# Optimization experiments

Measured on AMD Instinct MI355X. Metric: run time of the kernel, lower is better.

The kernel has to match this reference:

```python
"""One inference step of a 1-layer hybrid decoder trunk (Hymba-style parallel head groups).

Each layer: RMSNorm -> ONE combined input projection whose columns are partitioned between
  (A) a Mamba-2 SSD head group (32 heads x 64, 4 B/C groups, state 128, width-4 causal conv on x/B/C,
      per-token-exact chunked scan, D skip, SiLU z-gate + gated RMSNorm), and
  (B) a short gated convolution group (LFM2 style: y = B * conv3(C * h), times a SiLU gate path, RMSNorm),
concatenated -> ONE output projection -> residual add. Final RMSNorm. 16 learned meta tokens are
prepended to prompt sequences (their own leading partial chunk) and dropped from y_prompt.

Inputs:
  x_prompt (BATCH, SEQ, D_MODEL), x_sample (DEC_BATCH, DEC_SEQ, D_MODEL)
  state_ssm        (DEPTH, DEC_BATCH, SSD_HEADS, SSD_HEADDIM, SSD_STATE)  SSD recurrent state
  state_ssd_conv   (DEPTH, DEC_BATCH, SSD_CONV-1, D_XBC)  last 3 pre-conv x/B/C rows
  state_short_conv (DEPTH, DEC_BATCH, SC_CONV-1, D_SC)    last 2 pre-conv (C*h) rows
  weights (stacked over DEPTH).
Output tuple:
  (y_prompt (BATCH, SEQ, D_MODEL), y_sample (DEC_BATCH, DEC_SEQ, D_MODEL),
   ssm_prompt (DEPTH, BATCH, H, P, N), ssd_conv_prompt (DEPTH, BATCH, 3, D_XBC), short_conv_prompt (DEPTH, BATCH, 2, D_SC),
   ssm_sample (DEPTH, DEC_BATCH, H, P, N), ssd_conv_sample (DEPTH, DEC_BATCH, 3, D_XBC), short_conv_sample (DEPTH, DEC_BATCH, 2, D_SC))
"""
import math, functools
import jax, jax.numpy as jnp
from jax import lax

D_MODEL = 2048
BATCH = 4
SEQ = 2048
DEPTH = 1
DEC_BATCH = 128
DEC_SEQ = 1

N_META = 16
D_SSD = D_MODEL
SSD_HEADDIM = 64
SSD_HEADS = D_SSD // SSD_HEADDIM
SSD_GROUPS = 4
SSD_STATE = 128
SSD_CONV = 4
D_SC = D_MODEL
SC_CONV = 3
CHUNK = 128
EPS = 1e-5
D_GN = SSD_GROUPS * SSD_STATE
D_XBC = D_SSD + 2 * D_GN
D_MIX = D_SSD + D_SC
SPLITS = (D_SSD, D_SSD + D_XBC, D_SSD + D_XBC + SSD_HEADS,
          D_SSD + D_XBC + SSD_HEADS + D_SC, D_SSD + D_XBC + SSD_HEADS + 2 * D_SC,
          D_SSD + D_XBC + SSD_HEADS + 3 * D_SC)
D_IN_PROJ = D_SSD + D_XBC + SSD_HEADS + 4 * D_SC


def rmsnorm(x, g):
    xf = x.astype(jnp.float32)
    y = xf * lax.rsqrt(jnp.mean(xf * xf, axis=-1, keepdims=True) + EPS)
    return (y * g.astype(jnp.float32)).astype(x.dtype)


def causal_dwconv(x_full, w):
    k = w.shape[0]
    t = x_full.shape[1] - k + 1
    out = x_full[:, 0:t] * w[0]
    for i in range(1, k):
        out = out + x_full[:, i:i + t] * w[i]
    return out


def ssd_chunked(x, dt, a, bm, cm):
    b, L = x.shape[0], x.shape[1]
    nc = L // CHUNK
    r = SSD_HEADS // SSD_GROUPS
    xf = x.astype(jnp.float32).reshape(b, nc, CHUNK, SSD_GROUPS, r, SSD_HEADDIM)
    dtf = dt.reshape(b, nc, CHUNK, SSD_GROUPS, r)
    bf = bm.astype(jnp.float32).reshape(b, nc, CHUNK, SSD_GROUPS, SSD_STATE)
    cf = cm.astype(jnp.float32).reshape(b, nc, CHUNK, SSD_GROUPS, SSD_STATE)
    a_cs = jnp.cumsum(dtf * a.reshape(SSD_GROUPS, r), axis=2)
    xdt = xf * dtf[..., None]
    seg = a_cs[:, :, :, None] - a_cs[:, :, None]
    causal = jnp.tril(jnp.ones((CHUNK, CHUNK), dtype=bool))[:, :, None, None]
    decay = jnp.exp(jnp.where(causal, seg, -jnp.inf))
    cb = jnp.einsum('bclgn,bcsgn->bclsg', cf, bf)
    m = cb[..., None] * decay
    y_diag = jnp.einsum('bclsgr,bcsgrp->bclgrp', m, xdt)
    decay_end = jnp.exp(a_cs[:, :, -1:] - a_cs)
    states = jnp.einsum('bclgn,bclgr,bclgrp->bcgrpn', bf, decay_end, xdt)
    chunk_decay = jnp.exp(a_cs[:, :, -1])

    def step(s, inp):
        st, dc = inp
        return s * dc[..., None, None] + st, s

    s0 = jnp.zeros((b, SSD_GROUPS, r, SSD_HEADDIM, SSD_STATE), jnp.float32)
    s_fin, s_prev = lax.scan(step, s0, (jnp.moveaxis(states, 1, 0), jnp.moveaxis(chunk_decay, 1, 0)))
    s_prev = jnp.moveaxis(s_prev, 0, 1)
    y_off = jnp.einsum('bclgn,bcgrpn,bclgr->bclgrp', cf, s_prev, jnp.exp(a_cs))
    y = (y_diag + y_off).reshape(b, L, SSD_HEADS, SSD_HEADDIM)
    return y, s_fin.reshape(b, SSD_HEADS, SSD_HEADDIM, SSD_STATE)


def ssd_recurrent(x, dt, a, bm, cm, s0):
    b = x.shape[0]
    r = SSD_HEADS // SSD_GROUPS
    ar = a.reshape(SSD_GROUPS, r)

    def step(s, inp):
        xt, dtt, bt, ct = inp
        xt = xt.astype(jnp.float32).reshape(b, SSD_GROUPS, r, SSD_HEADDIM)
        dtt = dtt.reshape(b, SSD_GROUPS, r)
        s = s * jnp.exp(dtt * ar)[..., None, None] + jnp.einsum('bgrp,bgn->bgrpn', xt * dtt[..., None], bt.astype(jnp.float32))
        yt = jnp.einsum('bgrpn,bgn->bgrp', s, ct.astype(jnp.float32))
        return s, yt.reshape(b, SSD_HEADS, SSD_HEADDIM)

    s_init = s0.astype(jnp.float32).reshape(b, SSD_GROUPS, r, SSD_HEADDIM, SSD_STATE)
    xs_t = (jnp.moveaxis(x, 1, 0), jnp.moveaxis(dt, 1, 0), jnp.moveaxis(bm, 1, 0), jnp.moveaxis(cm, 1, 0))
    s_fin, ys = lax.scan(step, s_init, xs_t)
    return jnp.moveaxis(ys, 0, 1), s_fin.reshape(b, SSD_HEADS, SSD_HEADDIM, SSD_STATE)


def _mixer_layer(u, ssd_buf, sc_buf, ssm_state, norm_w, w_in, conv_ssd_w, conv_ssd_b, dt_bias, a_log,
                 d_skip, ssd_norm_w, conv_sc_w, sc_norm_w, w_out):
    b, t = u.shape[0], u.shape[1]
    hn = rmsnorm(u, norm_w)
    z_ssd, xbc, dt_raw, z_sc, b_sc, c_sc, h_sc = jnp.split(hn @ w_in, SPLITS, axis=-1)
    xbc_full = jnp.concatenate([ssd_buf.astype(xbc.dtype), xbc], axis=1)
    xbc_c = jax.nn.silu(causal_dwconv(xbc_full, conv_ssd_w) + conv_ssd_b)
    new_ssd_buf = xbc_full[:, -(SSD_CONV - 1):]
    xs = xbc_c[..., :D_SSD].reshape(b, t, SSD_HEADS, SSD_HEADDIM)
    bm = xbc_c[..., D_SSD:D_SSD + D_GN].reshape(b, t, SSD_GROUPS, SSD_STATE)
    cm = xbc_c[..., D_SSD + D_GN:].reshape(b, t, SSD_GROUPS, SSD_STATE)
    dt = jax.nn.softplus(dt_raw.astype(jnp.float32) + dt_bias.astype(jnp.float32))
    a = -jnp.exp(a_log.astype(jnp.float32))
    if ssm_state is None:
        pad = CHUNK - N_META
        padf = lambda v: jnp.pad(v, [(0, 0), (pad, 0)] + [(0, 0)] * (v.ndim - 2))
        y, new_state = ssd_chunked(padf(xs), padf(dt), a, padf(bm), padf(cm))
        y = y[:, pad:]
    else:
        y, new_state = ssd_recurrent(xs, dt, a, bm, cm, ssm_state)
    y = y + d_skip.astype(jnp.float32)[:, None] * xs.astype(jnp.float32)
    y = y.reshape(b, t, D_SSD) * jax.nn.silu(z_ssd.astype(jnp.float32))
    y_ssd = rmsnorm(y, ssd_norm_w).astype(u.dtype)
    v = c_sc * h_sc
    v_full = jnp.concatenate([sc_buf.astype(v.dtype), v], axis=1)
    new_sc_buf = v_full[:, -(SC_CONV - 1):]
    y_sc = b_sc * causal_dwconv(v_full, conv_sc_w)
    y_sc = rmsnorm(y_sc * jax.nn.silu(z_sc), sc_norm_w)
    out = jnp.concatenate([y_ssd, y_sc], axis=-1) @ w_out
    return u + out, new_state, new_ssd_buf, new_sc_buf


def setup_inputs(seed: int = 0) -> dict:
    key = jax.random.key(seed)
    ks = jax.random.split(key, 20)
    f32 = jnp.float32
    x_prompt = jax.random.normal(ks[0], (BATCH, SEQ, D_MODEL), f32)
    x_sample = jax.random.normal(ks[1], (DEC_BATCH, DEC_SEQ, D_MODEL), f32)
    state_ssm = 0.1 * jax.random.normal(ks[2], (DEPTH, DEC_BATCH, SSD_HEADS, SSD_HEADDIM, SSD_STATE), f32)
    state_ssd_conv = jax.random.normal(ks[3], (DEPTH, DEC_BATCH, SSD_CONV - 1, D_XBC), f32)
    state_short_conv = jax.random.normal(ks[4], (DEPTH, DEC_BATCH, SC_CONV - 1, D_SC), f32)
    meta_tokens = jax.random.normal(ks[5], (N_META, D_MODEL), f32)
    norm_w = 1.0 + 0.02 * jax.random.normal(ks[6], (DEPTH, D_MODEL), f32)
    w_in = jax.random.normal(ks[7], (DEPTH, D_MODEL, D_IN_PROJ), f32) * D_MODEL ** -0.5
    conv_ssd_w = jax.random.normal(ks[8], (DEPTH, SSD_CONV, D_XBC), f32) * SSD_CONV ** -0.5
    conv_ssd_b = 0.02 * jax.random.normal(ks[9], (DEPTH, D_XBC), f32)
    dt0 = jnp.exp(jax.random.uniform(ks[10], (DEPTH, SSD_HEADS), f32) * (math.log(0.1) - math.log(0.001)) + math.log(0.001))
    dt_bias = dt0 + jnp.log(-jnp.expm1(-dt0))
    a_log = jnp.log(jax.random.uniform(ks[11], (DEPTH, SSD_HEADS), f32, 1.0, 16.0))
    d_skip = 1.0 + 0.1 * jax.random.normal(ks[12], (DEPTH, SSD_HEADS), f32)
    ssd_norm_w = 1.0 + 0.02 * jax.random.normal(ks[13], (DEPTH, D_SSD), f32)
    conv_sc_w = jax.random.normal(ks[14], (DEPTH, SC_CONV, D_SC), f32) * SC_CONV ** -0.5
    sc_norm_w = 1.0 + 0.02 * jax.random.normal(ks[15], (DEPTH, D_SC), f32)
    w_out = jax.random.normal(ks[16], (DEPTH, D_MIX, D_MODEL), f32) * D_MIX ** -0.5
    final_norm_w = 1.0 + 0.02 * jax.random.normal(ks[17], (D_MODEL,), f32)
    return {"x_prompt": x_prompt, "x_sample": x_sample, "state_ssm": state_ssm,
            "state_ssd_conv": state_ssd_conv, "state_short_conv": state_short_conv,
            "meta_tokens": meta_tokens, "norm_w": norm_w, "w_in": w_in, "conv_ssd_w": conv_ssd_w,
            "conv_ssd_b": conv_ssd_b, "dt_bias": dt_bias, "a_log": a_log, "d_skip": d_skip,
            "ssd_norm_w": ssd_norm_w, "conv_sc_w": conv_sc_w, "sc_norm_w": sc_norm_w,
            "w_out": w_out, "final_norm_w": final_norm_w}


def reference(x_prompt, x_sample, state_ssm, state_ssd_conv, state_short_conv, meta_tokens, norm_w, w_in,
              conv_ssd_w, conv_ssd_b, dt_bias, a_log, d_skip, ssd_norm_w, conv_sc_w, sc_norm_w, w_out,
              final_norm_w):
    b_p = x_prompt.shape[0]
    meta = jnp.broadcast_to(meta_tokens.astype(x_prompt.dtype)[None], (b_p, N_META, D_MODEL))
    u_p = jnp.concatenate([meta, x_prompt], axis=1)
    u_s = x_sample
    ssm_p, cssd_p, csc_p, ssm_s, cssd_s, csc_s = [], [], [], [], [], []
    for l in range(DEPTH):
        lw = (norm_w[l], w_in[l], conv_ssd_w[l], conv_ssd_b[l], dt_bias[l], a_log[l], d_skip[l],
              ssd_norm_w[l], conv_sc_w[l], sc_norm_w[l], w_out[l])
        u_p, s1, c1, k1 = _mixer_layer(u_p, jnp.zeros((b_p, SSD_CONV - 1, D_XBC), u_p.dtype),
                                       jnp.zeros((b_p, SC_CONV - 1, D_SC), u_p.dtype), None, *lw)
        u_s, s2, c2, k2 = _mixer_layer(u_s, state_ssd_conv[l], state_short_conv[l], state_ssm[l], *lw)
        ssm_p.append(s1); cssd_p.append(c1); csc_p.append(k1)
        ssm_s.append(s2); cssd_s.append(c2); csc_s.append(k2)
    y_prompt = rmsnorm(u_p, final_norm_w)[:, N_META:]
    y_sample = rmsnorm(u_s, final_norm_w)
    return (y_prompt, y_sample, jnp.stack(ssm_p), jnp.stack(cssd_p), jnp.stack(csc_p),
            jnp.stack(ssm_s), jnp.stack(cssd_s), jnp.stack(csc_s))
```

## Files before the change

### kernel.hip

```cpp
#include <hip/hip_runtime.h>
#include <hip/hip_cooperative_groups.h>
#include <cstdio>
namespace cg = cooperative_groups;

#define LAS __attribute__((address_space(3)))
typedef unsigned short bf16_t;
typedef short bf16x8 __attribute__((ext_vector_type(8)));
typedef float f32x4 __attribute__((ext_vector_type(4)));
typedef float f32x16 __attribute__((ext_vector_type(16)));
typedef unsigned u32x4 __attribute__((ext_vector_type(4)));
typedef unsigned u32x2 __attribute__((ext_vector_type(2)));

#ifndef N_LAUNCH
#define N_LAUNCH 1
#endif
#define REP0 1
#define REP1 1
#define REP3 1
#define SCHED {0,6,0}

constexpr int DM = 2048;
constexpr int SEQ = 2048, NB = 4, NS = 128, NMETA = 16;
constexpr int NPROJ = 13344;
constexpr int NP = 13568;
// ... 17 lines not shown
constexpr size_t O_SCS = O_CSS + (size_t)NS * 3 * DXBC;

constexpr size_t WS_WIN = 0;
constexpr size_t WS_WOUT = WS_WIN + (size_t)NP * DM * 2;
constexpr size_t WS_HN = WS_WOUT + (size_t)DM * KO * 2;
constexpr size_t WS_PROJ = WS_HN + (size_t)MP * DM * 2;
constexpr size_t WS_YMIX = WS_PROJ + (size_t)MP * NP * 2;
constexpr size_t WS_SSQ1 = WS_YMIX + (size_t)MP * KO * 2;
constexpr size_t WS_SSQ2 = WS_SSQ1 + (size_t)MP * 4;
constexpr size_t WS_SSQ3 = WS_SSQ2 + (size_t)MP * 4;
constexpr size_t WS_SSQ4 = WS_SSQ3 + (size_t)8192 * 32 * 4;
constexpr size_t WS_XC = WS_SSQ4 + (size_t)128 * 128 * 4;
constexpr size_t WS_DTV = WS_XC + (size_t)MP * DXBC * 2;
constexpr size_t WS_BAR = WS_DTV + (size_t)MP * 32 * 4;
constexpr size_t WS_END = WS_BAR + 16384;

constexpr int LDS_BYTES = 147456;

struct Params {
    const float* x_prompt; const float* x_sample; const float* state_ssm; const float* state_ssd_conv; const float* state_short_conv;
    const float* meta; const float* norm_w; const float* w_in; const float* conv_ssd_w; const float* conv_ssd_b; const float* dt_bias;
    const float* a_log; const float* d_skip; const float* ssd_norm_w; const float* conv_sc_w; const float* sc_norm_w; const float* w_out;
    const float* final_norm_w;
    float* out; unsigned char* ws;
    int ph_lo, ph_hi, flags, pad;
};

__device__ __forceinline__ unsigned cvt_pk_bf16(float lo, float hi) { unsigned r; asm("v_cvt_pk_bf16_f32 %0, %1, %2" : "=v"(r) : "v"(lo), "v"(hi)); return r; }
__device__ __forceinline__ float bf_lo(unsigned u) { return __uint_as_float(u << 16); }
__device__ __forceinline__ float bf_hi(unsigned u) { return __uint_as_float(u & 0xffff0000u); }
__device__ __forceinline__ float bf1(bf16_t u) { return __uint_as_float(((unsigned)u) << 16); }
__device__ __forceinline__ float silu_f(float x) { return x * __builtin_amdgcn_rcpf(1.0f + __expf(-x)); }
__device__ __forceinline__ float softplus_f(float x) { return x > 20.f ? x : log1pf(__expf(x)); }
__device__ __forceinline__ float wave_sum(float v) {
#pragma unroll
    for (int o = 32; o >= 1; o >>= 1) v += __shfl_xor(v, o);
    return v;
}
__device__ __forceinline__ void unpack8(const u32x4 u, float (&f)[8]) {
    f[0] = bf_lo(u.x); f[1] = bf_hi(u.x); f[2] = bf_lo(u.y); f[3] = bf_hi(u.y); f[4] = bf_lo(u.z); f[5] = bf_hi(u.z); f[6] = bf_lo(u.w); f[7] = bf_hi(u.w);
}

namespace pg8 {
constexpr int BM = 256, BK = 64, HALF = 128, HTB = HALF * BK * 2, STAGE_BYTES = 8 * HTB, NXCD = 8, WGM = 8;
__device__ __forceinline__ int lds_byte(int r, int c) { const int st = (r >> 4) * 2 + (c >> 5), rr = r & 15, cc = c & 31, ob = rr * 64 + cc * 2; return st * 1024 + (ob ^ (((ob >> 9) & 1) << 5)); }
__device__ __forceinline__ void stage_rc(int b, int& R, int& C) { const int st = b / 1024, sb = b % 1024, swz = sb ^ (((sb >> 9) & 1) << 5); R = (st >> 1) * 16 + swz / 64; C = (st & 1) * 32 + (swz % 64) / 2; }
__device__ __forceinline__ int perm32(int rho) { const int n = rho >> 4, i = rho & 15; return 8 * (i >> 2) + 4 * n + (i & 3); }
struct Unit { int pm, pn; };
struct Gemm { const bf16_t* A; const bf16_t* Bt; int M, N, K; };
struct StaticOrder {
    int nM, nN, nwg, G, c;
    __device__ void init(int M, int N, int G_, int c_) { nM = M / BM; nN = N / BM; nwg = nM * nN; G = G_; c = c_; }
    __device__ bool next(int i, Unit& u) const {
        const long L = (long)i * G + c; if (L >= nwg) return false;
        int wgid = (int)L; { const int q = nwg / NXCD, r = nwg % NXCD, xcd = wgid % NXCD, off = wgid / NXCD; wgid = (xcd < r ? xcd * (q + 1) : r * (q + 1) + (xcd - r) * q) + off; }
        const int nig = WGM * nN, gid = wgid / nig, fm = gid * WGM, gsz = (nM - fm) < WGM ? (nM - fm) : WGM;
        u.pm = fm + ((wgid % nig) % gsz); u.pn = (wgid % nig) / gsz; return true;
    }
};

struct EpiProj {
    static constexpr bool PERM = true, MID = false;
    bf16_t* O; int ldc;
    __device__ __forceinline__ void mid(f32x4 (&acc)[2][2][4][2], const Unit& u, int wr, int wc, int fr, int fq) const {}
    __device__ __forceinline__ void operator()(const f32x4 (&acc)[2][2][4][2], const Unit& u, int wr, int wc, int fr, int fq) const {
        const int row0 = u.pm * BM + wr * 64 + fr; const int col0 = u.pn * BM + wc * 32 + 8 * fq;
#pragma unroll
        for (int ai = 0; ai < 2; ++ai)
#pragma unroll
// ... 260 lines not shown
#pragma unroll
    for (int k = 0; k < 4; ++k) { const f32x4 a = *(const f32x4*)(p.conv_ssd_w + k * DXBC + wcol), b = *(const f32x4*)(p.conv_ssd_w + k * DXBC + wcol + 4);
        w[k][0] = a[0]; w[k][1] = a[1]; w[k][2] = a[2]; w[k][3] = a[3]; w[k][4] = b[0]; w[k][5] = b[1]; w[k][6] = b[2]; w[k][7] = b[3]; }
    { const f32x4 a = *(const f32x4*)(p.conv_ssd_b + wcol), b = *(const f32x4*)(p.conv_ssd_b + wcol + 4);
      bias[0] = a[0]; bias[1] = a[1]; bias[2] = a[2]; bias[3] = a[3]; bias[4] = b[0]; bias[5] = b[1]; bias[6] = b[2]; bias[7] = b[3]; }
    float h0[8], h1[8], h2[8], cur[8];
    unpack8(raw[0], h0); unpack8(raw[1], h1); unpack8(raw[2], h2);
#pragma unroll
    for (int i = 0; i < NR; ++i) {
        unpack8(raw[i + 3], cur);
        float o[8];
#pragma unroll
        for (int j = 0; j < 8; ++j) { const float a = bias[j] + w[0][j] * h0[j] + w[1][j] * h1[j] + w[2][j] * h2[j] + w[3][j] * cur[j]; o[j] = silu_f(a); }
        st(i, o);
#pragma unroll
        for (int j = 0; j < 8; ++j) { h0[j] = h1[j]; h1[j] = h2[j]; h2[j] = cur[j]; }
    }
}

__device__ void conv_pre(const Params& p) {
    const bf16_t* proj = (const bf16_t*)(p.ws + WS_PROJ);
    bf16_t* xc = (bf16_t*)(p.ws + WS_XC); float* dtv = (float*)(p.ws + WS_DTV);
    const int gt = blockIdx.x * 512 + threadIdx.x, nthr = gridDim.x * 512;
    for (int T = gt; T < (ROW_S0 / 4) * 384; T += nthr) {
        const int cgp = T % 384, rg = T / 384; const int R0 = rg * 4, col = cgp * 8;
        const int lmin = (R0 % BROWS) != 0 ? -3 : 0;
        conv_rows<4>(p, R0, lmin, 0, CX + col, col, [&](int i, const float (&o)[8]) {
            u32x4 pk; pk.x = cvt_pk_bf16(o[0], o[1]); pk.y = cvt_pk_bf16(o[2], o[3]); pk.z = cvt_pk_bf16(o[4], o[5]); pk.w = cvt_pk_bf16(o[6], o[7]);
            *(u32x4*)(xc + (size_t)(R0 + i) * DXBC + col) = pk; });
    }
    for (int T = gt; T < ROW_S0 * 32; T += nthr) { const int R = T >> 5, h = T & 31; dtv[T] = softplus_f(bf1(proj[(size_t)R * NP + CDT + h]) + p.dt_bias[h]); }
}

__device__ void ssd_item(const Params& p, LAS unsigned char* lds, int item) {
    const int tid = threadIdx.x, lane = tid & 63, w = __builtin_amdgcn_readfirstlane(tid >> 6), r = lane & 31, hh = lane >> 5;
    const int pair = (item & 7) + 8 * (item >> 6), hg = (item >> 3) & 7;
    const int b = pair >> 2, g = pair & 3, h = g * 8 + hg;
    const bf16_t* proj = (const bf16_t*)(p.ws + WS_PROJ);
    const bf16_t* xc = (const bf16_t*)(p.ws + WS_XC);
    bf16_t* ymix = (bf16_t*)(p.ws + WS_YMIX);
    float* ssq1 = (float*)(p.ws + WS_SSQ1);
    LAS float* sm = (LAS float*)(lds + L_SC);
    const float a_neg = -__expf(p.a_log[h]), Dh = p.d_skip[h];
    const int l0 = (((tid >> 2) & 3) | ((tid >> 6) << 2)) * 4, n0 = ((tid & 3) | (((tid >> 4) & 3) << 2)) * 8; const int xl0 = (tid >> 3) * 2, p0 = (tid & 7) * 8;
    const int colB = 2048 + g * 128 + n0, colC = colB + 512, colX = h * 64 + p0;
    u32x4 pB[4], pC[4], pX[2];
#define SSD_PREFETCH(RB) do { \
        _Pragma("unroll") for (int i = 0; i < 4; ++i) { const size_t gg = (size_t)max((RB) + l0 + i, 0) * DXBC; pB[i] = *(const u32x4*)(xc + gg + colB); pC[i] = *(const u32x4*)(xc + gg + colC); } \
        _Pragma("unroll") for (int i = 0; i < 2; ++i) { const size_t gg = (size_t)max((RB) + xl0 + i, 0) * DXBC; pX[i] = *(const u32x4*)(xc + gg + colX); } } while (0)
    SSD_PREFETCH(b * BROWS - 112);
    for (int i = tid; i < 17408 / 4; i += 512) ((LAS unsigned*)(lds + L_SB))[i] = 0u;
    if (w == 1) { float d0, d1; scan_load(p, b * BROWS - 112, 112, h, d0, d1); scan_finish(sm, 0, d0, d1, a_neg); }
    f32x16 accS;
#pragma unroll
    for (int i = 0; i < 16; ++i) accS[i] = 0.f;
    const int lt = w < 4 ? (w >> 1) : 3 - ((w - 4) >> 1), pt = w & 1, pt2 = w >> 2, nt = w & 3;
    __syncthreads();
    for (int c = 0; c <= 16; ++c) {
        const int buf = c & 1; const int rb = b * BROWS + NMETA + (c - 1) * 128, lmin = (c == 0) ? 112 : -3; const int base = b * SEQ + (c - 1) * 128;
        {
            unsigned bt[8][2], xt[8];
#pragma unroll
            for (int i = 0; i < 4; ++i) {
                const bool valid = (l0 + i) >= lmin;
                const u32x4 vb = valid ? pB[i] : (u32x4){0u, 0u, 0u, 0u}, vc = valid ? pC[i] : (u32x4){0u, 0u, 0u, 0u};
                *(LAS u32x4*)(lds + L_BS + (l0 + i) * PIT + n0 * 2) = vb;
                *(LAS u32x4*)(lds + L_CS + (l0 + i) * PIT + n0 * 2) = vc;
                float f[8]; unpack8(vb, f);
                const float wl = sm[F_WV + buf * 128 + l0 + i];
#pragma unroll
                for (int j = 0; j < 8; ++j) { const unsigned q = cvt_pk_bf16(f[j] * wl, 0.f);
                    if (i & 1) bt[j][i >> 1] |= q << 16; else bt[j][i >> 1] = q & 0xffffu; }
            }
#pragma unroll
            for (int j = 0; j < 8; ++j) *(LAS u32x2*)(lds + L_BT + (n0 + j) * PIT + l0 * 2) = (u32x2){bt[j][0], bt[j][1]};
#pragma unroll
            for (int i = 0; i < 2; ++i) {
                const bool valid = (xl0 + i) >= lmin;
                const u32x4 vx = valid ? pX[i] : (u32x4){0u, 0u, 0u, 0u};
                const unsigned ws4[4] = {vx.x, vx.y, vx.z, vx.w};
#pragma unroll
                for (int j = 0; j < 8; ++j) { const unsigned q = (j & 1) ? (ws4[j >> 1] >> 16) : (ws4[j >> 1] & 0xffffu);
                    if (i & 1) xt[j] |= q << 16; else xt[j] = q; }
            }
#pragma unroll
            for (int j = 0; j < 8; ++j) *(LAS unsigned*)(lds + L_XT + (p0 + j) * PIT + xl0 * 2) = xt[j];
        }
        u32x2 zr[4];
        if (c > 0) {
#pragma unroll
            for (int k = 0; k < 4; ++k) zr[k] = *(const u32x2*)(proj + (size_t)(rb + lt * 32 + r) * NP + CZ + h * 64 + pt * 32 + 8 * k + 4 * hh);
        }
        float sd0 = 0.f, sd1 = 0.f;
        if (w == 1 && c < 16) scan_load(p, rb + 128, -3, h, sd0, sd1);
        if (c < 16) SSD_PREFETCH(rb + 128);
        __syncthreads();
        f32x16 cb0, cb1;
#pragma unroll
        for (int i = 0; i < 16; ++i) { cb0[i] = 0.f; cb1[i] = 0.f; }
        const int st0 = 2 * (w & 1);
        if (c > 0) {
            if (st0 <= lt) {
#pragma unroll
                for (int ks = 0; ks < 8; ++ks) {
                    const bf16x8 a = *(const LAS bf16x8*)(lds + L_CS + (lt * 32 + r) * PIT + (ks * 16 + hh * 8) * 2);
                    const bf16x8 b0 = *(const LAS bf16x8*)(lds + L_BS + (st0 * 32 + r) * PIT + (ks * 16 + hh * 8) * 2);
                    cb0 = __builtin_amdgcn_mfma_f32_32x32x16_bf16(a, b0, cb0, 0, 0, 0);
                    if (st0 + 1 <= lt) { const bf16x8 b1 = *(const LAS bf16x8*)(lds + L_BS + ((st0 + 1) * 32 + r) * PIT + (ks * 16 + hh * 8) * 2);
                        cb1 = __builtin_amdgcn_mfma_f32_32x32x16_bf16(a, b1, cb1, 0, 0, 0); }
                }
            }
        }
        __syncthreads();
        if (c > 0 && st0 <= lt) {
#pragma unroll
            for (int i = 0; i < 16; ++i) { const int l = lt * 32 + (i & 3) + 8 * (i >> 2) + 4 * hh;
                *(LAS bf16_t*)(lds + L_BS + l * PIT + (st0 * 32 + r) * 2) = (bf16_t)(cvt_pk_bf16(cb0[i], 0.f) & 0xffffu);
                if (st0 + 1 <= lt) *(LAS bf16_t*)(lds + L_BS + l * PIT + ((st0 + 1) * 32 + r) * 2) = (bf16_t)(cvt_pk_bf16(cb1[i], 0.f) & 0xffffu); }
        }
        __syncthreads();
        f32x16 aD, aO;
#pragma unroll
        for (int i = 0; i < 16; ++i) { aD[i] = 0.f; aO[i] = 0.f; }
        if (c > 0) {
            const int lrow = lt * 32 + r; const float acl = sm[F_ACS + buf * 128 + lrow];
            for (int ks = 0; ks < 2 * (lt + 1); ++ks) {
                const int s0 = ks * 16 + hh * 8;
                const u32x4 craw = *(const LAS u32x4*)(lds + L_BS + lrow * PIT + s0 * 2);
                float cbv[8]; unpack8(craw, cbv);
                const f32x4 as0 = *(const LAS f32x4*)(sm + F_ACS + buf * 128 + s0), as1 = *(const LAS f32x4*)(sm + F_ACS + buf * 128 + s0 + 4);
                const f32x4 dt0 = *(const LAS f32x4*)(sm + F_DT + buf * 128 + s0), dt1 = *(const LAS f32x4*)(sm + F_DT + buf * 128 + s0 + 4);
                float mv[8];
#pragma unroll
                for (int j = 0; j < 8; ++j) { const float as = j < 4 ? as0[j & 3] : as1[j & 3]; const float dd = j < 4 ? dt0[j & 3] : dt1[j & 3];
                    mv[j] = (s0 + j <= lrow) ? cbv[j] * __expf(acl - as) * dd : 0.f; }
                u32x4 ap; ap.x = cvt_pk_bf16(mv[0], mv[1]); ap.y = cvt_pk_bf16(mv[2], mv[3]); ap.z = cvt_pk_bf16(mv[4], mv[5]); ap.w = cvt_pk_bf16(mv[6], mv[7]);
                const bf16x8 a = __builtin_bit_cast(bf16x8, ap);
                const bf16x8 bx = *(const LAS bf16x8*)(lds + L_XT + (pt * 32 + r) * PIT + s0 * 2);
                aD = __builtin_amdgcn_mfma_f32_32x32x16_bf16(bx, a, aD, 0, 0, 0);
            }
#pragma unroll
            for (int ks = 0; ks < 8; ++ks) {
                const bf16x8 a = *(const LAS bf16x8*)(lds + L_CS + lrow * PIT + (ks * 16 + hh * 8) * 2);
                const bf16x8 bs = *(const LAS bf16x8*)(lds + L_SB + (pt * 32 + r) * PIT + (ks * 16 + hh * 8) * 2);
                aO = __builtin_amdgcn_mfma_f32_32x32x16_bf16(bs, a, aO, 0, 0, 0);
            }
        }
        {
            const float dec = __expf(sm[F_AEND + buf]);
#pragma unroll
            for (int i = 0; i < 16; ++i) accS[i] *= dec;
#pragma unroll
            for (int ks = 0; ks < 8; ++ks) {
                const bf16x8 a = *(const LAS bf16x8*)(lds + L_XT + (pt2 * 32 + r) * PIT + (ks * 16 + hh * 8) * 2);
                const bf16x8 bb = *(const LAS bf16x8*)(lds + L_BT + (nt * 32 + r) * PIT + (ks * 16 + hh * 8) * 2);
                accS = __builtin_amdgcn_mfma_f32_32x32x16_bf16(a, bb, accS, 0, 0, 0);
            }
        }
        if (w == 1 && c < 16) scan_finish(sm, buf ^ 1, sd0, sd1, a_neg);
        if (c > 0) {
            const int l = lt * 32 + r; const float eacs = __expf(sm[F_ACS + buf * 128 + l]);
            float q = 0.f;
#pragma unroll
            for (int k = 0; k < 4; ++k) {
                const int pl = pt * 32 + 8 * k + 4 * hh;
                const float z4[4] = {bf_lo(zr[k].x), bf_hi(zr[k].x), bf_lo(zr[k].y), bf_hi(zr[k].y)};
                float gv[4];
#pragma unroll
                for (int j = 0; j < 4; ++j) { const int i = 4 * k + j;
                    const float xv = bf1(*(const LAS bf16_t*)(lds + L_XT + (pl + j) * PIT + l * 2));
                    const float y = aD[i] + eacs * aO[i] + Dh * xv;
                    gv[j] = y * silu_f(z4[j]); q += gv[j] * gv[j]; }
                u32x2 pk; pk.x = cvt_pk_bf16(gv[0], gv[1]); pk.y = cvt_pk_bf16(gv[2], gv[3]);
                *(u32x2*)(ymix + (size_t)(base + l) * KO + h * 64 + pl) = pk;
            }
            q += __shfl_xor(q, 32);
            if (hh == 0) sm[F_SSL + pt * 128 + l] = q;
        }
        __syncthreads();
        if (c > 0 && tid < 128) unsafeAtomicAdd(ssq1 + base + tid, sm[F_SSL + tid] + sm[F_SSL + 128 + tid]);
#pragma unroll
        for (int i = 0; i < 16; ++i) { const int pp = pt2 * 32 + (i & 3) + 8 * (i >> 2) + 4 * hh;
            *(LAS bf16_t*)(lds + L_SB + pp * PIT + (nt * 32 + r) * 2) = (bf16_t)(cvt_pk_bf16(accS[i], 0.f) & 0xffffu); }
    }
#undef SSD_PREFETCH
    float* so = p.out + O_SSMP + ((size_t)(b * 32 + h) * 64) * 128;
#pragma unroll
    for (int i = 0; i < 16; ++i) { const int pp = pt2 * 32 + (i & 3) + 8 * (i >> 2) + 4 * hh; so[(size_t)pp * 128 + nt * 32 + r] = accS[i]; }
// ... 7 lines not shown
    __syncthreads();
    float s = 0.f;
#pragma unroll
    for (int i = 0; i < 8; ++i) s += red[i];
    return s;
}

__device__ void decode_item(const Params& p, LAS unsigned char* lds, int j) {
    const int tid = threadIdx.x, lane = tid & 63, w = tid >> 6;
    const bf16_t* proj = (const bf16_t*)(p.ws + WS_PROJ);
    bf16_t* ymix = (bf16_t*)(p.ws + WS_YMIX);
    const int R = YROW_S0 + j;
    const bf16_t* prow = proj + (size_t)(ROW_S0 + j) * NP;
    LAS float* xc = (LAS float*)lds;
    LAS float* yv = xc + 3072;
    LAS float* dts = yv + 2048;
    LAS float* dAs = dts + 32;
    LAS float* red = dAs + 32;
    {
        const float* cs = p.state_ssd_conv + (size_t)j * 3 * DXBC; float* co = p.out + O_CSS + (size_t)j * 3 * DXBC;
#pragma unroll
        for (int k = 0; k < 6; ++k) { const int col = tid + 512 * k;
            const float raw = bf1(prow[CX + col]); const float s0 = cs[col], s1 = cs[DXBC + col], s2 = cs[2 * DXBC + col];
            const float a = p.conv_ssd_b[col] + p.conv_ssd_w[col] * s0 + p.conv_ssd_w[DXBC + col] * s1 + p.conv_ssd_w[2 * DXBC + col] * s2 + p.conv_ssd_w[3 * DXBC + col] * raw;
            xc[col] = silu_f(a);
            co[col] = s1; co[DXBC + col] = s2; co[2 * DXBC + col] = raw; }
        if (tid < 32) { const float d = softplus_f(bf1(prow[CDT + tid]) + p.dt_bias[tid]); dts[tid] = d; dAs[tid] = __expf(d * (-__expf(p.a_log[tid]))); }
    }
    __syncthreads();
    {
        const int g = w >> 1, q = lane & 31, half = lane >> 5;
        const f32x4 Bq = *(const LAS f32x4*)(xc + 2048 + g * 128 + 4 * q), Cq = *(const LAS f32x4*)(xc + 2560 + g * 128 + 4 * q);
        const float* sin = p.state_ssm + (size_t)j * 32 * 64 * 128; float* sout = p.out + O_SSMS + (size_t)j * 32 * 64 * 128;
        for (int hq = 0; hq < 4; ++hq) {
            const int h = 4 * w + hq; const float dtv = dts[h], dA = dAs[h], Dh = p.d_skip[h];
            for (int it0 = 0; it0 < 32; it0 += 16) {
                f32x4 sv[16];
#pragma unroll
                for (int u = 0; u < 16; ++u) { const int pp = 2 * (it0 + u) + half; sv[u] = __builtin_nontemporal_load((const f32x4*)(sin + ((size_t)h * 64 + pp) * 128 + 4 * q)); }
#pragma unroll
                for (int u = 0; u < 16; ++u) { const int pp = 2 * (it0 + u) + half; const float xv = xc[h * 64 + pp]; const float xd = xv * dtv;
                    const f32x4 sn = sv[u] * dA + Bq * xd;
                    __builtin_nontemporal_store(sn, (f32x4*)(sout + ((size_t)h * 64 + pp) * 128 + 4 * q));
                    float yp = (sn[0] * Cq[0] + sn[1] * Cq[1]) + (sn[2] * Cq[2] + sn[3] * Cq[3]);
#pragma unroll
                    for (int o = 16; o >= 1; o >>= 1) yp += __shfl_xor(yp, o);
                    if (q == 0) yv[h * 64 + pp] = yp + Dh * xv; }
            }
        }
    }
    __syncthreads();
    {
        const int c0 = tid * 4; const u32x2 zz = *(const u32x2*)(prow + CZ + c0);
        const float z[4] = {bf_lo(zz.x), bf_hi(zz.x), bf_lo(zz.y), bf_hi(zz.y)};
        float gv[4]; float ss = 0.f;
#pragma unroll
        for (int k = 0; k < 4; ++k) { gv[k] = yv[c0 + k] * silu_f(z[k]); ss += gv[k] * gv[k]; }
        const float tot = block_sum(ss, red); const float rs = __builtin_amdgcn_rsqf(tot * (1.0f / 2048.f) + EPS);
        u32x2 pk; pk.x = cvt_pk_bf16(gv[0] * rs, gv[1] * rs); pk.y = cvt_pk_bf16(gv[2] * rs, gv[3] * rs);
        *(u32x2*)(ymix + (size_t)R * KO + c0) = pk;
    }
    {
        const int c0 = tid * 4;
        const u32x2 zz = *(const u32x2*)(prow + CZS + c0), bb = *(const u32x2*)(prow + CBS + c0), cc = *(const u32x2*)(prow + CCS + c0), hh4 = *(const u32x2*)(prow + CHS + c0);
        const float z[4] = {bf_lo(zz.x), bf_hi(zz.x), bf_lo(zz.y), bf_hi(zz.y)}, bv[4] = {bf_lo(bb.x), bf_hi(bb.x), bf_lo(bb.y), bf_hi(bb.y)};
        const float cv[4] = {bf_lo(cc.x), bf_hi(cc.x), bf_lo(cc.y), bf_hi(cc.y)}, hv[4] = {bf_lo(hh4.x), bf_hi(hh4.x), bf_lo(hh4.y), bf_hi(hh4.y)};
        const float* ss_in = p.state_short_conv + (size_t)j * 2 * DM; float* so = p.out + O_SCS + (size_t)j * 2 * DM;
        const f32x4 s0 = *(const f32x4*)(ss_in + c0), s1 = *(const f32x4*)(ss_in + DM + c0);
        const f32x4 w0 = *(const f32x4*)(p.conv_sc_w + c0), w1 = *(const f32x4*)(p.conv_sc_w + DM + c0), w2 = *(const f32x4*)(p.conv_sc_w + 2 * DM + c0);
        float y[4]; f32x4 vn; float ss = 0.f;
#pragma unroll
        for (int k = 0; k < 4; ++k) { const float v = cv[k] * hv[k]; vn[k] = v; y[k] = bv[k] * (w0[k] * s0[k] + w1[k] * s1[k] + w2[k] * v) * silu_f(z[k]); ss += y[k] * y[k]; }
        *(f32x4*)(so + c0) = s1; *(f32x4*)(so + DM + c0) = vn;
        const float tot = block_sum(ss, red); const float rs = __builtin_amdgcn_rsqf(tot * (1.0f / 2048.f) + EPS);
        u32x2 pk; pk.x = cvt_pk_bf16(y[0] * rs, y[1] * rs); pk.y = cvt_pk_bf16(y[2] * rs, y[3] * rs);
        *(u32x2*)(ymix + (size_t)R * KO + 2048 + c0) = pk;
    }
    __syncthreads();
}

__device__ void sc_item(const Params& p, int item) {
    const int tid = threadIdx.x, lane = tid & 63, w = tid >> 6;
    const bf16_t* proj = (const bf16_t*)(p.ws + WS_PROJ);
    bf16_t* ymix = (bf16_t*)(p.ws + WS_YMIX);
    float* ssq2 = (float*)(p.ws + WS_SSQ2);
    const int t0 = item * 64; const int b = t0 >> 11, tpos = t0 & 2047;
    const int pr0 = t0 + NMETA * (b + 1);
    const int c0 = w * 256 + lane * 4;
    const f32x4 w0 = *(const f32x4*)(p.conv_sc_w + c0), w1 = *(const f32x4*)(p.conv_sc_w + DM + c0), w2 = *(const f32x4*)(p.conv_sc_w + 2 * DM + c0);
    f32x4 vm2, vm1;
    {
        const int g2 = pr0 - 2, g1 = pr0 - 1;
        const u32x2 c2 = *(const u32x2*)(proj + (size_t)g2 * NP + CCS + c0), h2 = *(const u32x2*)(proj + (size_t)g2 * NP + CHS + c0);
        const u32x2 c1 = *(const u32x2*)(proj + (size_t)g1 * NP + CCS + c0), h1 = *(const u32x2*)(proj + (size_t)g1 * NP + CHS + c0);
        vm2 = (f32x4){bf_lo(c2.x) * bf_lo(h2.x), bf_hi(c2.x) * bf_hi(h2.x), bf_lo(c2.y) * bf_lo(h2.y), bf_hi(c2.y) * bf_hi(h2.y)};
        vm1 = (f32x4){bf_lo(c1.x) * bf_lo(h1.x), bf_hi(c1.x) * bf_hi(h1.x), bf_lo(c1.y) * bf_lo(h1.y), bf_hi(c1.y) * bf_hi(h1.y)};
    }
    for (int i0 = 0; i0 < 64; i0 += 8) {
        u32x2 zz[8], bb[8], cc[8], hh[8];
#pragma unroll
        for (int u = 0; u < 8; ++u) { const bf16_t* pr = proj + (size_t)(pr0 + i0 + u) * NP + c0;
            zz[u] = *(const u32x2*)(pr + CZS); bb[u] = *(const u32x2*)(pr + CBS); cc[u] = *(const u32x2*)(pr + CCS); hh[u] = *(const u32x2*)(pr + CHS); }
#pragma unroll
        for (int u = 0; u < 8; ++u) { const int t = t0 + i0 + u;
            const f32x4 v = (f32x4){bf_lo(cc[u].x) * bf_lo(hh[u].x), bf_hi(cc[u].x) * bf_hi(hh[u].x), bf_lo(cc[u].y) * bf_lo(hh[u].y), bf_hi(cc[u].y) * bf_hi(hh[u].y)};
            const f32x4 z = (f32x4){bf_lo(zz[u].x), bf_hi(zz[u].x), bf_lo(zz[u].y), bf_hi(zz[u].y)};
            const f32x4 bv = (f32x4){bf_lo(bb[u].x), bf_hi(bb[u].x), bf_lo(bb[u].y), bf_hi(bb[u].y)};
            const f32x4 cv = w0 * vm2 + w1 * vm1 + w2 * v;
            f32x4 y; float ss = 0.f;
#pragma unroll
            for (int k = 0; k < 4; ++k) { y[k] = bv[k] * cv[k] * silu_f(z[k]); ss += y[k] * y[k]; }
            ss = wave_sum(ss);
            if (lane == 0) atomicAdd(ssq2 + t, ss);
            u32x2 pk; pk.x = cvt_pk_bf16(y[0], y[1]); pk.y = cvt_pk_bf16(y[2], y[3]);
            *(u32x2*)(ymix + (size_t)t * KO + 2048 + c0) = pk;
            if ((t & 2047) == 2047) { float* so = p.out + O_SCP + (size_t)b * 2 * DM; *(f32x4*)(so + c0) = vm1; *(f32x4*)(so + DM + c0) = v; }
            vm2 = vm1; vm1 = v; }
    }
    if (tpos == 2048 - 64) {
        float* co = p.out + O_CSP + (size_t)b * 3 * DXBC;
        for (int i = tid; i < 3 * DXBC; i += 512) { const int rr = i / DXBC, col = i - rr * DXBC; co[i] = bf1(proj[(size_t)(b * BROWS + NMETA + 2045 + rr) * NP + CX + col]); }
    }
}

__device__ void sample_outproj(const Params& p, LAS unsigned char* lds) {
    const int tid = threadIdx.x, lane = tid & 63, w = tid >> 6;
    const bf16_t* ymix = (const bf16_t*)(p.ws + WS_YMIX); const bf16_t* WoutT = (const bf16_t*)(p.ws + WS_WOUT);
    const int strip = blockIdx.x >> 1, rhalf = blockIdx.x & 1; const int n0 = strip * 16;
    const int rg = w & 3, kh = w >> 2;
    const int fr = lane & 15, fq = lane >> 4;
    const bf16_t* ap = ymix + (size_t)(YROW_S0 + rhalf * 64 + rg * 16 + fr) * KO + kh * 2048 + fq * 8;
    const bf16_t* bp = WoutT + (size_t)(n0 + fr) * KO + kh * 2048 + fq * 8;
    f32x4 acc = (f32x4){0.f, 0.f, 0.f, 0.f};
    for (int ks = 0; ks < 64; ks += 16) {
        bf16x8 a[16], b[16];
#pragma unroll
        for (int u = 0; u < 16; ++u) { a[u] = *(const bf16x8*)(ap + (ks + u) * 32); b[u] = *(const bf16x8*)(bp + (ks + u) * 32); }
#pragma unroll
        for (int u = 0; u < 16; ++u) acc = __builtin_amdgcn_mfma_f32_16x16x32_bf16(a[u], b[u], acc, 0, 0, 0);
    }
    LAS f32x4* ex = (LAS f32x4*)lds;
    if (kh == 1) ex[rg * 64 + lane] = acc;
    __syncthreads();
    if (kh == 0) {
        acc += ex[rg * 64 + lane];
#pragma unroll
        for (int i = 0; i < 4; ++i) { const int srow = rhalf * 64 + rg * 16 + fq * 4 + i; p.out[O_YS + (size_t)srow * DM + n0 + fr] = acc[i]; }
    }
    __syncthreads();
}

// ... 173 lines not shown
```

Before: 829.6 us.

## Fuse SSD CB matmul into the intra-chunk pass, swizzle LDS, and pipeline decode loads

The intra-chunk C·Bᵀ product is now computed per 32-row sub-tile in registers and fed directly into the diagonal-block MFMA. This removes the LDS write-back of CB and two block barriers. The Bᵀ tile in LDS gets an XOR swizzle to reduce bank conflicts. The decode-state update and the short-conv loop are double-buffered, so the next loads overlap current compute. Wave reductions use DPP plus transposed multi-value butterflies, which issues fewer shuffles and atomics. The cost is more register pressure, and the off-diagonal CB tiles are recomputed per wave.

Result: no change. 828.3 us (-0.1%).

```diff
diff --git a/kernel.hip b/kernel.hip
--- a/kernel.hip
+++ b/kernel.hip
@@ -73,9 +73,11 @@
 __device__ __forceinline__ float bf1(bf16_t u) { return __uint_as_float(((unsigned)u) << 16); }
 __device__ __forceinline__ float silu_f(float x) { return x * __builtin_amdgcn_rcpf(1.0f + __expf(-x)); }
 __device__ __forceinline__ float softplus_f(float x) { return x > 20.f ? x : log1pf(__expf(x)); }
+template <int CTRL> __device__ __forceinline__ float dpp_f(float v) { return __int_as_float(__builtin_amdgcn_update_dpp(0, __float_as_int(v), CTRL, 0xF, 0xF, false)); }
+__device__ __forceinline__ float sum8_dpp(float v) { v += dpp_f<0xB1>(v); v += dpp_f<0x4E>(v); v += dpp_f<0x141>(v); return v; }
 __device__ __forceinline__ float wave_sum(float v) {
-#pragma unroll
-    for (int o = 32; o >= 1; o >>= 1) v += __shfl_xor(v, o);
+    v = sum8_dpp(v);
+    v += __shfl_xor(v, 8); v += __shfl_xor(v, 16); v += __shfl_xor(v, 32);
     return v;
 }
 __device__ __forceinline__ void unpack8(const u32x4 u, float (&f)[8]) {
@@ -402,6 +404,8 @@
     for (int T = gt; T < ROW_S0 * 32; T += nthr) { const int R = T >> 5, h = T & 31; dtv[T] = softplus_f(bf1(proj[(size_t)R * NP + CDT + h]) + p.dt_bias[h]); }
 }
 
+__device__ __forceinline__ int swz(int row, int l) { return row * PIT + ((((l >> 3) ^ (row >> 3)) & 15) << 4) + ((l & 7) << 1); }
+
 __device__ void ssd_item(const Params& p, LAS unsigned char* lds, int item) {
     const int tid = threadIdx.x, lane = tid & 63, w = __builtin_amdgcn_readfirstlane(tid >> 6), r = lane & 31, hh = lane >> 5;
     const int pair = (item & 7) + 8 * (item >> 6), hg = (item >> 3) & 7;
@@ -443,7 +447,7 @@
                     if (i & 1) bt[j][i >> 1] |= q << 16; else bt[j][i >> 1] = q & 0xffffu; }
             }
 #pragma unroll
-            for (int j = 0; j < 8; ++j) *(LAS u32x2*)(lds + L_BT + (n0 + j) * PIT + l0 * 2) = (u32x2){bt[j][0], bt[j][1]};
+            for (int j = 0; j < 8; ++j) *(LAS u32x2*)(lds + L_BT + swz(n0 + j, l0)) = (u32x2){bt[j][0], bt[j][1]};
 #pragma unroll
             for (int i = 0; i < 2; ++i) {
                 const bool valid = (xl0 + i) >= lmin;
@@ -465,49 +469,38 @@
         if (w == 1 && c < 16) scan_load(p, rb + 128, -3, h, sd0, sd1);
         if (c < 16) SSD_PREFETCH(rb + 128);
         __syncthreads();
-        f32x16 cb0, cb1;
-#pragma unroll
-        for (int i = 0; i < 16; ++i) { cb0[i] = 0.f; cb1[i] = 0.f; }
-        const int st0 = 2 * (w & 1);
-        if (c > 0) {
-            if (st0 <= lt) {
-#pragma unroll
-                for (int ks = 0; ks < 8; ++ks) {
-                    const bf16x8 a = *(const LAS bf16x8*)(lds + L_CS + (lt * 32 + r) * PIT + (ks * 16 + hh * 8) * 2);
-                    const bf16x8 b0 = *(const LAS bf16x8*)(lds + L_BS + (st0 * 32 + r) * PIT + (ks * 16 + hh * 8) * 2);
-                    cb0 = __builtin_amdgcn_mfma_f32_32x32x16_bf16(a, b0, cb0, 0, 0, 0);
-                    if (st0 + 1 <= lt) { const bf16x8 b1 = *(const LAS bf16x8*)(lds + L_BS + ((st0 + 1) * 32 + r) * PIT + (ks * 16 + hh * 8) * 2);
-                        cb1 = __builtin_amdgcn_mfma_f32_32x32x16_bf16(a, b1, cb1, 0, 0, 0); }
-                }
-            }
-        }
-        __syncthreads();
-        if (c > 0 && st0 <= lt) {
-#pragma unroll
-            for (int i = 0; i < 16; ++i) { const int l = lt * 32 + (i & 3) + 8 * (i >> 2) + 4 * hh;
-                *(LAS bf16_t*)(lds + L_BS + l * PIT + (st0 * 32 + r) * 2) = (bf16_t)(cvt_pk_bf16(cb0[i], 0.f) & 0xffffu);
-                if (st0 + 1 <= lt) *(LAS bf16_t*)(lds + L_BS + l * PIT + ((st0 + 1) * 32 + r) * 2) = (bf16_t)(cvt_pk_bf16(cb1[i], 0.f) & 0xffffu); }
-        }
-        __syncthreads();
         f32x16 aD, aO;
 #pragma unroll
         for (int i = 0; i < 16; ++i) { aD[i] = 0.f; aO[i] = 0.f; }
         if (c > 0) {
             const int lrow = lt * 32 + r; const float acl = sm[F_ACS + buf * 128 + lrow];
-            for (int ks = 0; ks < 2 * (lt + 1); ++ks) {
-                const int s0 = ks * 16 + hh * 8;
-                const u32x4 craw = *(const LAS u32x4*)(lds + L_BS + lrow * PIT + s0 * 2);
-                float cbv[8]; unpack8(craw, cbv);
-                const f32x4 as0 = *(const LAS f32x4*)(sm + F_ACS + buf * 128 + s0), as1 = *(const LAS f32x4*)(sm + F_ACS + buf * 128 + s0 + 4);
-                const f32x4 dt0 = *(const LAS f32x4*)(sm + F_DT + buf * 128 + s0), dt1 = *(const LAS f32x4*)(sm + F_DT + buf * 128 + s0 + 4);
-                float mv[8];
-#pragma unroll
-                for (int j = 0; j < 8; ++j) { const float as = j < 4 ? as0[j & 3] : as1[j & 3]; const float dd = j < 4 ? dt0[j & 3] : dt1[j & 3];
-                    mv[j] = (s0 + j <= lrow) ? cbv[j] * __expf(acl - as) * dd : 0.f; }
-                u32x4 ap; ap.x = cvt_pk_bf16(mv[0], mv[1]); ap.y = cvt_pk_bf16(mv[2], mv[3]); ap.z = cvt_pk_bf16(mv[4], mv[5]); ap.w = cvt_pk_bf16(mv[6], mv[7]);
-                const bf16x8 a = __builtin_bit_cast(bf16x8, ap);
-                const bf16x8 bx = *(const LAS bf16x8*)(lds + L_XT + (pt * 32 + r) * PIT + s0 * 2);
-                aD = __builtin_amdgcn_mfma_f32_32x32x16_bf16(bx, a, aD, 0, 0, 0);
+            for (int st = 0; st <= lt; ++st) {
+                f32x16 cb;
+#pragma unroll
+                for (int i = 0; i < 16; ++i) cb[i] = 0.f;
+#pragma unroll
+                for (int ks = 0; ks < 8; ++ks) {
+                    const bf16x8 a = *(const LAS bf16x8*)(lds + L_BS + (st * 32 + r) * PIT + (ks * 16 + hh * 8) * 2);
+                    const bf16x8 bc = *(const LAS bf16x8*)(lds + L_CS + lrow * PIT + (ks * 16 + hh * 8) * 2);
+                    cb = __builtin_amdgcn_mfma_f32_32x32x16_bf16(a, bc, cb, 0, 0, 0);
+                }
+                float mv[16];
+#pragma unroll
+                for (int g4 = 0; g4 < 4; ++g4) {
+                    const int sb = st * 32 + 8 * g4 + 4 * hh;
+                    const f32x4 as = *(const LAS f32x4*)(sm + F_ACS + buf * 128 + sb), dd = *(const LAS f32x4*)(sm + F_DT + buf * 128 + sb);
+#pragma unroll
+                    for (int j = 0; j < 4; ++j) mv[4 * g4 + j] = (sb + j <= lrow) ? cb[4 * g4 + j] * __expf(acl - as[j]) * dd[j] : 0.f;
+                }
+#pragma unroll
+                for (int sp = 0; sp < 2; ++sp) {
+                    u32x4 bp; bp.x = cvt_pk_bf16(mv[8 * sp + 0], mv[8 * sp + 1]); bp.y = cvt_pk_bf16(mv[8 * sp + 2], mv[8 * sp + 3]);
+                    bp.z = cvt_pk_bf16(mv[8 * sp + 4], mv[8 * sp + 5]); bp.w = cvt_pk_bf16(mv[8 * sp + 6], mv[8 * sp + 7]);
+                    const u32x2 xlo = *(const LAS u32x2*)(lds + L_XT + (pt * 32 + r) * PIT + (st * 32 + 16 * sp + 4 * hh) * 2);
+                    const u32x2 xhi = *(const LAS u32x2*)(lds + L_XT + (pt * 32 + r) * PIT + (st * 32 + 16 * sp + 8 + 4 * hh) * 2);
+                    const u32x4 ap = (u32x4){xlo.x, xlo.y, xhi.x, xhi.y};
+                    aD = __builtin_amdgcn_mfma_f32_32x32x16_bf16(__builtin_bit_cast(bf16x8, ap), __builtin_bit_cast(bf16x8, bp), aD, 0, 0, 0);
+                }
             }
 #pragma unroll
             for (int ks = 0; ks < 8; ++ks) {
@@ -523,7 +516,7 @@
 #pragma unroll
             for (int ks = 0; ks < 8; ++ks) {
                 const bf16x8 a = *(const LAS bf16x8*)(lds + L_XT + (pt2 * 32 + r) * PIT + (ks * 16 + hh * 8) * 2);
-                const bf16x8 bb = *(const LAS bf16x8*)(lds + L_BT + (nt * 32 + r) * PIT + (ks * 16 + hh * 8) * 2);
+                const bf16x8 bb = *(const LAS bf16x8*)(lds + L_BT + swz(nt * 32 + r, ks * 16 + hh * 8));
                 accS = __builtin_amdgcn_mfma_f32_32x32x16_bf16(a, bb, accS, 0, 0, 0);
             }
         }
@@ -597,22 +590,29 @@
         const int g = w >> 1, q = lane & 31, half = lane >> 5;
         const f32x4 Bq = *(const LAS f32x4*)(xc + 2048 + g * 128 + 4 * q), Cq = *(const LAS f32x4*)(xc + 2560 + g * 128 + 4 * q);
         const float* sin = p.state_ssm + (size_t)j * 32 * 64 * 128; float* sout = p.out + O_SSMS + (size_t)j * 32 * 64 * 128;
-        for (int hq = 0; hq < 4; ++hq) {
-            const int h = 4 * w + hq; const float dtv = dts[h], dA = dAs[h], Dh = p.d_skip[h];
-            for (int it0 = 0; it0 < 32; it0 += 16) {
-                f32x4 sv[16];
-#pragma unroll
-                for (int u = 0; u < 16; ++u) { const int pp = 2 * (it0 + u) + half; sv[u] = __builtin_nontemporal_load((const f32x4*)(sin + ((size_t)h * 64 + pp) * 128 + 4 * q)); }
-#pragma unroll
-                for (int u = 0; u < 16; ++u) { const int pp = 2 * (it0 + u) + half; const float xv = xc[h * 64 + pp]; const float xd = xv * dtv;
-                    const f32x4 sn = sv[u] * dA + Bq * xd;
-                    __builtin_nontemporal_store(sn, (f32x4*)(sout + ((size_t)h * 64 + pp) * 128 + 4 * q));
-                    float yp = (sn[0] * Cq[0] + sn[1] * Cq[1]) + (sn[2] * Cq[2] + sn[3] * Cq[3]);
-#pragma unroll
-                    for (int o = 16; o >= 1; o >>= 1) yp += __shfl_xor(yp, o);
-                    if (q == 0) yv[h * 64 + pp] = yp + Dh * xv; }
-            }
-        }
+        const int b4 = (lane >> 4) & 1, b3 = (lane >> 3) & 1;
+#define DEC_LOAD(buf, bi) do { const int h_ = 4 * w + ((bi) >> 1), it0_ = ((bi) & 1) * 16; \
+            _Pragma("unroll") for (int u = 0; u < 16; ++u) buf[u] = __builtin_nontemporal_load((const f32x4*)(sin + ((size_t)h_ * 64 + 2 * (it0_ + u) + half) * 128 + 4 * q)); } while (0)
+#define DEC_PROC(buf, bi) do { const int h_ = 4 * w + ((bi) >> 1), it0_ = ((bi) & 1) * 16; const float dtv = dts[h_], dA = dAs[h_], Dh = p.d_skip[h_]; \
+            float yp[16]; \
+            _Pragma("unroll") for (int u = 0; u < 16; ++u) { const int pp = 2 * (it0_ + u) + half; const float xd = xc[h_ * 64 + pp] * dtv; \
+                const f32x4 sn = buf[u] * dA + Bq * xd; \
+                __builtin_nontemporal_store(sn, (f32x4*)(sout + ((size_t)h_ * 64 + pp) * 128 + 4 * q)); \
+                yp[u] = (sn[0] * Cq[0] + sn[1] * Cq[1]) + (sn[2] * Cq[2] + sn[3] * Cq[3]); } \
+            float a8[8], a4[4]; \
+            _Pragma("unroll") for (int k = 0; k < 8; ++k) { const float snd = b4 ? yp[k] : yp[8 + k], kp = b4 ? yp[8 + k] : yp[k]; a8[k] = kp + __shfl_xor(snd, 16); } \
+            _Pragma("unroll") for (int k = 0; k < 4; ++k) { const float snd = b3 ? a8[k] : a8[4 + k], kp = b3 ? a8[4 + k] : a8[k]; a4[k] = sum8_dpp(kp + __shfl_xor(snd, 8)); } \
+            if ((lane & 7) == 0) { _Pragma("unroll") for (int k = 0; k < 4; ++k) { const int pp = 2 * (it0_ + 8 * b4 + 4 * b3 + k) + half; yv[h_ * 64 + pp] = a4[k] + Dh * xc[h_ * 64 + pp]; } } } while (0)
+        f32x4 bufA[16], bufB[16];
+        DEC_LOAD(bufA, 0);
+        for (int bi = 0; bi < 8; bi += 2) {
+            DEC_LOAD(bufB, bi + 1);
+            DEC_PROC(bufA, bi);
+            if (bi + 2 < 8) DEC_LOAD(bufA, bi + 2);
+            DEC_PROC(bufB, bi + 1);
+        }
+#undef DEC_LOAD
+#undef DEC_PROC
     }
     __syncthreads();
     {
@@ -661,27 +661,37 @@
         vm2 = (f32x4){bf_lo(c2.x) * bf_lo(h2.x), bf_hi(c2.x) * bf_hi(h2.x), bf_lo(c2.y) * bf_lo(h2.y), bf_hi(c2.y) * bf_hi(h2.y)};
         vm1 = (f32x4){bf_lo(c1.x) * bf_lo(h1.x), bf_hi(c1.x) * bf_hi(h1.x), bf_lo(c1.y) * bf_lo(h1.y), bf_hi(c1.y) * bf_hi(h1.y)};
     }
-    for (int i0 = 0; i0 < 64; i0 += 8) {
-        u32x2 zz[8], bb[8], cc[8], hh[8];
-#pragma unroll
-        for (int u = 0; u < 8; ++u) { const bf16_t* pr = proj + (size_t)(pr0 + i0 + u) * NP + c0;
-            zz[u] = *(const u32x2*)(pr + CZS); bb[u] = *(const u32x2*)(pr + CBS); cc[u] = *(const u32x2*)(pr + CCS); hh[u] = *(const u32x2*)(pr + CHS); }
-#pragma unroll
-        for (int u = 0; u < 8; ++u) { const int t = t0 + i0 + u;
-            const f32x4 v = (f32x4){bf_lo(cc[u].x) * bf_lo(hh[u].x), bf_hi(cc[u].x) * bf_hi(hh[u].x), bf_lo(cc[u].y) * bf_lo(hh[u].y), bf_hi(cc[u].y) * bf_hi(hh[u].y)};
-            const f32x4 z = (f32x4){bf_lo(zz[u].x), bf_hi(zz[u].x), bf_lo(zz[u].y), bf_hi(zz[u].y)};
-            const f32x4 bv = (f32x4){bf_lo(bb[u].x), bf_hi(bb[u].x), bf_lo(bb[u].y), bf_hi(bb[u].y)};
-            const f32x4 cv = w0 * vm2 + w1 * vm1 + w2 * v;
-            f32x4 y; float ss = 0.f;
-#pragma unroll
-            for (int k = 0; k < 4; ++k) { y[k] = bv[k] * cv[k] * silu_f(z[k]); ss += y[k] * y[k]; }
-            ss = wave_sum(ss);
-            if (lane == 0) atomicAdd(ssq2 + t, ss);
-            u32x2 pk; pk.x = cvt_pk_bf16(y[0], y[1]); pk.y = cvt_pk_bf16(y[2], y[3]);
-            *(u32x2*)(ymix + (size_t)t * KO + 2048 + c0) = pk;
-            if ((t & 2047) == 2047) { float* so = p.out + O_SCP + (size_t)b * 2 * DM; *(f32x4*)(so + c0) = vm1; *(f32x4*)(so + DM + c0) = v; }
-            vm2 = vm1; vm1 = v; }
-    }
+    const int b5 = lane >> 5, b4 = (lane >> 4) & 1, b3 = (lane >> 3) & 1;
+#define SC_LOAD(Z, B, C, H, i0_) do { _Pragma("unroll") for (int u = 0; u < 8; ++u) { const bf16_t* pr = proj + (size_t)(pr0 + (i0_) + u) * NP + c0; \
+            Z[u] = *(const u32x2*)(pr + CZS); B[u] = *(const u32x2*)(pr + CBS); C[u] = *(const u32x2*)(pr + CCS); H[u] = *(const u32x2*)(pr + CHS); } } while (0)
+#define SC_PROC(Z, B, C, H, i0_) do { float ssr[8]; \
+        _Pragma("unroll") for (int u = 0; u < 8; ++u) { const int t = t0 + (i0_) + u; \
+            const f32x4 v = (f32x4){bf_lo(C[u].x) * bf_lo(H[u].x), bf_hi(C[u].x) * bf_hi(H[u].x), bf_lo(C[u].y) * bf_lo(H[u].y), bf_hi(C[u].y) * bf_hi(H[u].y)}; \
+            const f32x4 z = (f32x4){bf_lo(Z[u].x), bf_hi(Z[u].x), bf_lo(Z[u].y), bf_hi(Z[u].y)}; \
+            const f32x4 bv = (f32x4){bf_lo(B[u].x), bf_hi(B[u].x), bf_lo(B[u].y), bf_hi(B[u].y)}; \
+            const f32x4 cv = w0 * vm2 + w1 * vm1 + w2 * v; \
+            f32x4 y; float ss = 0.f; \
+            _Pragma("unroll") for (int k = 0; k < 4; ++k) { y[k] = bv[k] * cv[k] * silu_f(z[k]); ss += y[k] * y[k]; } \
+            ssr[u] = ss; \
+            u32x2 pk; pk.x = cvt_pk_bf16(y[0], y[1]); pk.y = cvt_pk_bf16(y[2], y[3]); \
+            *(u32x2*)(ymix + (size_t)t * KO + 2048 + c0) = pk; \
+            if ((t & 2047) == 2047) { float* so = p.out + O_SCP + (size_t)b * 2 * DM; *(f32x4*)(so + c0) = vm1; *(f32x4*)(so + DM + c0) = v; } \
+            vm2 = vm1; vm1 = v; } \
+        float s4[4], s2[2]; \
+        _Pragma("unroll") for (int k = 0; k < 4; ++k) { const float snd = b5 ? ssr[k] : ssr[4 + k], kp = b5 ? ssr[4 + k] : ssr[k]; s4[k] = kp + __shfl_xor(snd, 32); } \
+        _Pragma("unroll") for (int k = 0; k < 2; ++k) { const float snd = b4 ? s4[k] : s4[2 + k], kp = b4 ? s4[2 + k] : s4[k]; s2[k] = kp + __shfl_xor(snd, 16); } \
+        float s1; { const float snd = b3 ? s2[0] : s2[1], kp = b3 ? s2[1] : s2[0]; s1 = sum8_dpp(kp + __shfl_xor(snd, 8)); } \
+        if ((lane & 7) == 0) unsafeAtomicAdd(ssq2 + t0 + (i0_) + 4 * b5 + 2 * b4 + b3, s1); } while (0)
+    u32x2 zA[8], bA[8], cA[8], hA[8], zB[8], bB[8], cB[8], hB[8];
+    SC_LOAD(zA, bA, cA, hA, 0);
+    for (int i0 = 0; i0 < 64; i0 += 16) {
+        SC_LOAD(zB, bB, cB, hB, i0 + 8);
+        SC_PROC(zA, bA, cA, hA, i0);
+        if (i0 + 16 < 64) SC_LOAD(zA, bA, cA, hA, i0 + 16);
+        SC_PROC(zB, bB, cB, hB, i0 + 8);
+    }
+#undef SC_LOAD
+#undef SC_PROC
     if (tpos == 2048 - 64) {
         float* co = p.out + O_CSP + (size_t)b * 3 * DXBC;
         for (int i = tid; i < 3 * DXBC; i += 512) { const int rr = i / DXBC, col = i - rr * DXBC; co[i] = bf1(proj[(size_t)(b * BROWS + NMETA + 2045 + rr) * NP + CX + col]); }
```
